# Optimization experiments

Hardware: AMD Instinct MI355X
Metric: run time of the kernel (lower is better)

The kernel has to match this reference:

```python
"""Hybrid bidirectional encoder block (1 layer), parallel head groups (Hymba-style).

The mixing sub-layer has one pre-RMSNorm, one combined input projection and one output
projection. The mixing width D_INNER = D_MODEL is split into two head groups:
  * group A (512 ch): 4 bidirectional mLSTM heads (head dim 128), chunkwise-parallel,
    exponential input gate, sigmoid forget gate, running-max stabiliser; one forward and
    one backward scan with separate i/f gate columns, the two directions summed.
  * group B (512 ch): bidirectional Hyena order-2 operator. Implicit per-channel filters of
    length L = SEQ are produced by an FFN with sine activations over sinusoidal position
    features times an exponential-decay window. The forward and backward filters are
    separate outputs, joined into one two-sided kernel and applied by FFT with zero padding
    to 2L. The gates come from width-3 centred convolved projections.
Each group output is RMS-normalised per head / channel group, then the groups are
concatenated and passed through a single output projection. The channel mixer is a dense
squared-ReLU MLP. Both sub-layers use sandwich RMSNorm (pre and post); the post-norm output
is added to the residual.

Inputs : x (BATCH, SEQ, D_MODEL) float32 plus parameters (see setup_inputs).
Output : (BATCH, SEQ, D_MODEL).
"""
import math
import jax, jax.numpy as jnp
from jax import lax

D_MODEL = 1024
BATCH = 4
SEQ = 4096
DEPTH = 1

D_INNER = D_MODEL
M_WIDTH = D_INNER // 2
M_HEADS = 4
M_HEAD_DIM = M_WIDTH // M_HEADS
H_WIDTH = D_INNER - M_WIDTH
H_GROUPS = 8
HYENA_ORDER = 2
N_DIR = 2
CHUNK = 128
FILTER_EMB = 33
FILTER_HIDDEN = 64
N_SIN = 3
DECAY_TARGET = 1e-2
FAST_DECAY_PCT = 0.3
SLOW_DECAY_PCT = 1.5
D_FF = 4 * D_MODEL
N_GATE = 2 * N_DIR * M_HEADS
EPS = 1e-6

OFF_MQ = 0
OFF_MK = OFF_MQ + M_WIDTH
OFF_HV = OFF_MK + M_WIDTH
OFF_HX1 = OFF_HV + H_WIDTH
OFF_HX2 = OFF_HX1 + H_WIDTH
N_CONV = OFF_HX2 + H_WIDTH
OFF_MV = N_CONV
OFF_MO = OFF_MV + M_WIDTH
OFF_GATE = OFF_MO + M_WIDTH
N_IN = OFF_GATE + N_GATE


def rms_norm(x, w):
    xf = x.astype(jnp.float32)
    y = xf * lax.rsqrt(jnp.mean(xf * xf, axis=-1, keepdims=True) + EPS)
    return (y * w.astype(jnp.float32)).astype(x.dtype)


def short_conv3(u, w, b):
    up = jnp.pad(u, ((0, 0), (1, 1), (0, 0)))
    return up[:, :-2] * w[0] + up[:, 1:-1] * w[1] + up[:, 2:] * w[2] + b


def mlstm_chunkwise(q, k, v, log_i, log_f):
    """One-direction stabilised mLSTM. q,k,v (B,H,S,D) f32; log_i, log_f (B,H,S).
    Returns (B,H,S,D) = (C_t q_t) / max(|n_t . q_t|, 1)."""
    B, H, S, D = q.shape
    L = CHUNK
    NC = S // L
    qc = q.reshape(B, H, NC, L, D)
    kc = k.reshape(B, H, NC, L, D)
    vc = v.reshape(B, H, NC, L, D)
    li = log_i.reshape(B, H, NC, L)
    bcum = jnp.cumsum(log_f.reshape(B, H, NC, L), axis=-1)
    g = bcum[..., -1]
    a = g[..., None] - bcum + li

    def step(carry, xs):
        C, n, m = carry
        k_c, v_c, a_c, g_c = xs
        m_new = jnp.maximum(g_c + m, jnp.max(a_c, axis=-1))
        decay = jnp.exp(g_c + m - m_new)
        w = jnp.exp(a_c - m_new[..., None])
        C_new = decay[..., None, None] * C + jnp.einsum('bhl,bhld,bhle->bhde', w, k_c, v_c)
        n_new = decay[..., None] * n + jnp.einsum('bhl,bhld->bhd', w, k_c)
        return (C_new, n_new, m_new), (C, n, m)

    init = (jnp.zeros((B, H, D, D), jnp.float32),
            jnp.zeros((B, H, D), jnp.float32),
            jnp.zeros((B, H), jnp.float32))
    xs = (jnp.moveaxis(kc, 2, 0), jnp.moveaxis(vc, 2, 0),
          jnp.moveaxis(a, 2, 0), jnp.moveaxis(g, 2, 0))
    _, (C_s, n_s, m_s) = lax.scan(step, init, xs)
    C_s = jnp.moveaxis(C_s, 0, 2)
    n_s = jnp.moveaxis(n_s, 0, 2)
    m_s = jnp.moveaxis(m_s, 0, 2)

    causal = jnp.tril(jnp.ones((L, L), dtype=bool))
    dmat = bcum[..., :, None] - bcum[..., None, :] + li[..., None, :]
    dmat = jnp.where(causal, dmat, -jnp.inf)
    inter_log = bcum + m_s[..., None]
    m_t = jnp.maximum(inter_log, jnp.max(dmat, axis=-1))
    wts = jnp.exp(dmat - m_t[..., None])
    s_qk = jnp.einsum('bhctd,bhcsd->bhcts', qc, kc) * wts
    inter_scale = jnp.exp(inter_log - m_t)
    num = (jnp.einsum('bhcts,bhcse->bhcte', s_qk, vc)
           + inter_scale[..., None] * jnp.einsum('bhctd,bhcde->bhcte', qc, C_s))
    den = s_qk.sum(-1) + inter_scale * jnp.einsum('bhctd,bhcd->bhct', qc, n_s)
    h = num / jnp.maximum(jnp.abs(den), jnp.exp(-m_t))[..., None]
    return h.reshape(B, H, S, D)


def hyena_filters(L, w1, b1, w2, b2, w3, b3, w4, freq):
    """Implicit filters (L, N_DIR, HYENA_ORDER, H_WIDTH) from positions 0..L-1."""
    bands = (FILTER_EMB - 1) // 2
    t = jnp.linspace(0.0, 1.0, L, dtype=jnp.float32)[:, None]
    t_resc = jnp.arange(L, dtype=jnp.float32)[:, None]
    ang = 2.0 * math.pi * t_resc / L
    f = jnp.linspace(1e-4, bands - 1, bands, dtype=jnp.float32)[None, :]
    z = jnp.concatenate([t, jnp.cos(f * ang), -jnp.sin(f * ang)], axis=-1)
    fr = freq.astype(jnp.float32)
    h = jnp.sin(fr[0] * (z @ w1.astype(jnp.float32) + b1.astype(jnp.float32)))
    h = jnp.sin(fr[1] * (h @ w2.astype(jnp.float32) + b2.astype(jnp.float32)))
    h = jnp.sin(fr[2] * (h @ w3.astype(jnp.float32) + b3.astype(jnp.float32)))
    h = (h @ w4.astype(jnp.float32)).reshape(L, N_DIR, HYENA_ORDER, H_WIDTH)
    max_decay = math.log(DECAY_TARGET) / FAST_DECAY_PCT
    min_decay = math.log(DECAY_TARGET) / SLOW_DECAY_PCT
    deltas = jnp.linspace(min_decay, max_decay, H_WIDTH, dtype=jnp.float32)
    window = jnp.exp(-t[:, :, None, None] * jnp.abs(deltas))
    return h * window


def two_sided_fft_conv(u, k_fwd, k_bwd, bias):
    """y_t = sum_{s<=t} k_fwd[t-s] u_s + sum_{s>t} k_bwd[s-t] u_s + bias*u_t.
    u (B,S,C) f32; k_fwd,k_bwd (S,C)."""
    S = u.shape[1]
    kern = jnp.concatenate([k_fwd, jnp.zeros_like(k_fwd[:1]), k_bwd[:0:-1]], axis=0)
    K = jnp.fft.rfft(kern, axis=0)
    U = jnp.fft.rfft(u, n=2 * S, axis=1)
    y = jnp.fft.irfft(U * K[None], n=2 * S, axis=1)[:, :S]
    return y + u * bias


def group_rms(u, n_groups, w):
    B, S, C = u.shape
    ug = u.reshape(B, S, n_groups, C // n_groups)
    ug = ug * lax.rsqrt(jnp.mean(ug * ug, axis=-1, keepdims=True) + EPS)
    return ug.reshape(B, S, C) * w.astype(jnp.float32)


def setup_inputs(seed: int = 0) -> dict:
    key = jax.random.key(seed)
    ks = jax.random.split(key, 32)
    f32 = jnp.float32
    nrm = lambda k, shape, scale: jax.random.normal(k, shape, f32) * scale
    gain = lambda k, n: 1.0 + 0.05 * jax.random.normal(k, (n,), f32)
    i_bias = nrm(ks[6], (M_HEADS,), 0.1)
    f_bias = jnp.linspace(3.0, 6.0, M_HEADS, dtype=f32) + nrm(ks[7], (M_HEADS,), 0.1)
    i_bias_b = nrm(ks[8], (M_HEADS,), 0.1)
    f_bias_b = jnp.linspace(3.0, 6.0, M_HEADS, dtype=f32) + nrm(ks[9], (M_HEADS,), 0.1)
    return {
        "x": jax.random.normal(ks[0], (BATCH, SEQ, D_MODEL), f32),
        "norm_mix_pre": gain(ks[1], D_MODEL),
        "norm_mix_post": gain(ks[2], D_MODEL),
        "norm_mlp_pre": gain(ks[3], D_MODEL),
        "norm_mlp_post": gain(ks[4], D_MODEL),
        "w_in": nrm(ks[5], (D_MODEL, N_IN), D_MODEL ** -0.5),
        "b_gates": jnp.concatenate([i_bias, f_bias, i_bias_b, f_bias_b]),
        "conv_w": nrm(ks[10], (3, N_CONV), 3 ** -0.5),
        "conv_b": nrm(ks[11], (N_CONV,), 0.02),
        "mlstm_norm_w": gain(ks[12], M_WIDTH),
        "hyena_norm_w": gain(ks[13], H_WIDTH),
        "filt_w1": nrm(ks[14], (FILTER_EMB, FILTER_HIDDEN), FILTER_EMB ** -0.5),
        "filt_b1": nrm(ks[15], (FILTER_HIDDEN,), 0.02),
        "filt_w2": nrm(ks[16], (FILTER_HIDDEN, FILTER_HIDDEN), FILTER_HIDDEN ** -0.5),
        "filt_b2": nrm(ks[17], (FILTER_HIDDEN,), 0.02),
        "filt_w3": nrm(ks[18], (FILTER_HIDDEN, FILTER_HIDDEN), FILTER_HIDDEN ** -0.5),
        "filt_b3": nrm(ks[19], (FILTER_HIDDEN,), 0.02),
        "filt_w4": nrm(ks[20], (FILTER_HIDDEN, N_DIR * HYENA_ORDER * H_WIDTH), FILTER_HIDDEN ** -0.5),
        "filt_freq": 1.0 + 0.05 * jax.random.normal(ks[21], (N_SIN, FILTER_HIDDEN), f32),
        "filt_bias": nrm(ks[22], (HYENA_ORDER, H_WIDTH), 0.1),
        "w_out": nrm(ks[23], (D_INNER, D_MODEL), D_INNER ** -0.5),
        "w_mlp_in": nrm(ks[24], (D_MODEL, D_FF), D_MODEL ** -0.5),
        "w_mlp_out": nrm(ks[25], (D_FF, D_MODEL), D_FF ** -0.5),
    }


def reference(x, norm_mix_pre, norm_mix_post, norm_mlp_pre, norm_mlp_post, w_in, b_gates,
              conv_w, conv_b, mlstm_norm_w, hyena_norm_w, filt_w1, filt_b1, filt_w2, filt_b2,
              filt_w3, filt_b3, filt_w4, filt_freq, filt_bias, w_out, w_mlp_in, w_mlp_out):
    B, S, _ = x.shape
    f32 = jnp.float32
    for _layer in range(DEPTH):
        hn = rms_norm(x, norm_mix_pre)
        proj = (hn @ w_in).astype(f32)
        cv = short_conv3(proj[..., :N_CONV], conv_w.astype(f32), conv_b.astype(f32))

        def heads(u):
            return u.reshape(B, S, M_HEADS, M_HEAD_DIM).transpose(0, 2, 1, 3)
        q = heads(jax.nn.silu(cv[..., OFF_MQ:OFF_MQ + M_WIDTH]))
        k = heads(jax.nn.silu(cv[..., OFF_MK:OFF_MK + M_WIDTH])) * (M_HEAD_DIM ** -0.5)
        v = heads(proj[..., OFF_MV:OFF_MV + M_WIDTH])
        o_gate = jax.nn.sigmoid(proj[..., OFF_MO:OFF_MO + M_WIDTH])
        gates = (proj[..., OFF_GATE:OFF_GATE + N_GATE] + b_gates.astype(f32)).transpose(0, 2, 1)
        gates = gates.reshape(B, 2 * N_DIR, M_HEADS, S)
        h_fwd = mlstm_chunkwise(q, k, v, gates[:, 0], jax.nn.log_sigmoid(gates[:, 1]))
        flip = lambda u: jnp.flip(u, axis=2)
        h_bwd = flip(mlstm_chunkwise(flip(q), flip(k), flip(v), flip(gates[:, 2]),
                                     flip(jax.nn.log_sigmoid(gates[:, 3]))))
        h_m = (h_fwd + h_bwd).transpose(0, 2, 1, 3).reshape(B, S, M_WIDTH) * o_gate
        y_m = group_rms(h_m, M_HEADS, mlstm_norm_w)

        filt = hyena_filters(S, filt_w1, filt_b1, filt_w2, filt_b2, filt_w3, filt_b3,
                             filt_w4, filt_freq)
        fb = filt_bias.astype(f32)
        z = cv[..., OFF_HV:OFF_HV + H_WIDTH]
        z = cv[..., OFF_HX1:OFF_HX1 + H_WIDTH] * two_sided_fft_conv(z, filt[:, 0, 0], filt[:, 1, 0], fb[0])
        z = cv[..., OFF_HX2:OFF_HX2 + H_WIDTH] * two_sided_fft_conv(z, filt[:, 0, 1], filt[:, 1, 1], fb[1])
        y_h = group_rms(z, H_GROUPS, hyena_norm_w)

        mix = jnp.concatenate([y_m, y_h], axis=-1).astype(x.dtype) @ w_out
        x = x + rms_norm(mix, norm_mix_post)

        hm = rms_norm(x, norm_mlp_pre)
        ff = jnp.square(jax.nn.relu(hm @ w_mlp_in)) @ w_mlp_out
        x = x + rms_norm(ff, norm_mlp_post)
    return x
```

## Files before the change

### kernel.hip

```cpp
#if defined(__HIP_DEVICE_COMPILE__)
#pragma clang attribute push(__attribute__((target("no-packed-fp32-ops"))), apply_to = function)
#endif
#include <hip/hip_runtime.h>
#include <hip/hip_cooperative_groups.h>
#include <cstdio>
namespace cg = cooperative_groups;

#ifndef MULTI_LAUNCH
#define MULTI_LAUNCH 0
#endif

typedef unsigned short u16;
using bf16x8 = __attribute__((ext_vector_type(8))) short;
using f32x16 = __attribute__((ext_vector_type(16))) float;
#define DI __device__ __forceinline__
#define MFMA(a, b, c) __builtin_amdgcn_mfma_f32_32x32x16_bf16((a), (b), (c), 0, 0, 0)

constexpr int SEQ = 4096, DM = 1024, NTOK = 16384, NIN = 3600, NINP = 3712, DFF = 4096;
constexpr float EPS = 1e-6f;
constexpr size_t MiB = 1u << 20;
constexpr size_t OFF_WINT = 0, OFF_WOUTT = 8 * MiB, OFF_W1T = 10 * MiB, OFF_W2T = 18 * MiB;
constexpr size_t OFF_XN = 26 * MiB, OFF_QA = 26 * MiB, OFF_KA = 42 * MiB;
constexpr size_t OFF_FILT = 58 * MiB, OFF_QKPRE = 90 * MiB, OFF_A2 = 90 * MiB;
constexpr size_t OFF_HYT = 122 * MiB, OFF_VT = 170 * MiB, OFF_OG = 186 * MiB, OFF_GATES = 202 * MiB;
// ... 136 lines not shown
DI void filter_unit(const Params& p, int unit, char* smem) {
  float* sz = (float*)smem;
  float* hA = sz + 8 * 33 + 8;
  float* hB = hA + 8 * 64;
  float* hT = hB + 8 * 64;
  const int tid = opaque_tid();
  const int l0 = unit * 8;
  for (int idx = tid; idx < 8 * 33; idx += 256) {
    const int pp = idx / 33, f = idx - pp * 33;
    const float l = (float)(l0 + pp);
    float v;
    if (f == 0) v = l / 4095.f;
    else {
      const int jb = (f - 1) & 15;
      const float fj = 1e-4f + (float)jb * ((15.f - 1e-4f) / 15.f);
      const float ang = 6.283185307179586f * l / 4096.f;
      v = (f <= 16) ? fcos(fj * ang) : -fsin(fj * ang);
    }
    sz[idx] = v;
  }
  const int o = tid & 63, pq = tid >> 6;
  {
    const float bb = p.filt_b1[o], fr = p.filt_freq[o];
    __syncthreads();
    float s0 = bb, s1 = bb;
#pragma unroll 1
    for (int f0 = 0; f0 < 33; f0 += 11) {
      float wc[11];
#pragma unroll
      for (int f = 0; f < 11; ++f) wc[f] = p.filt_w1[(f0 + f) * 64 + o];
#pragma unroll
      for (int f = 0; f < 11; ++f) { s0 += sz[pq * 33 + f0 + f] * wc[f]; s1 += sz[(pq + 4) * 33 + f0 + f] * wc[f]; }
    }
    hA[pq * 64 + o] = fsin(fr * s0);
    hA[(pq + 4) * 64 + o] = fsin(fr * s1);
  }
  {
    const float bb = p.filt_b2[o], fr = p.filt_freq[64 + o];
    __syncthreads();
    float s0 = bb, s1 = bb;
#pragma unroll 1
    for (int k0 = 0; k0 < 64; k0 += 16) {
      float wc[16];
#pragma unroll
      for (int k = 0; k < 16; ++k) wc[k] = p.filt_w2[(k0 + k) * 64 + o];
#pragma unroll
      for (int k = 0; k < 16; ++k) { s0 += hA[pq * 64 + k0 + k] * wc[k]; s1 += hA[(pq + 4) * 64 + k0 + k] * wc[k]; }
    }
    hB[pq * 64 + o] = fsin(fr * s0);
    hB[(pq + 4) * 64 + o] = fsin(fr * s1);
  }
  {
    const float bb = p.filt_b3[o], fr = p.filt_freq[128 + o];
    __syncthreads();
    float s0 = bb, s1 = bb;
#pragma unroll 1
    for (int k0 = 0; k0 < 64; k0 += 16) {
      float wc[16];
#pragma unroll
      for (int k = 0; k < 16; ++k) wc[k] = p.filt_w3[(k0 + k) * 64 + o];
#pragma unroll
      for (int k = 0; k < 16; ++k) { s0 += hB[pq * 64 + k0 + k] * wc[k]; s1 += hB[(pq + 4) * 64 + k0 + k] * wc[k]; }
    }
    hT[o * 8 + pq] = fsin(fr * s0);
    hT[o * 8 + pq + 4] = fsin(fr * s1);
  }
  __syncthreads();
  float* filt = (float*)(p.ws + OFF_FILT);
  const float min_decay = -3.0701134573253944f, max_decay = -15.350567286626973f;
#pragma unroll 1
  for (int cc = 0; cc < 8; ++cc) {
    const int col = tid + 256 * cc;
    float acc[8];
#pragma unroll
    for (int q = 0; q < 8; ++q) acc[q] = 0.f;
#pragma unroll 1
    for (int k0 = 0; k0 < 64; k0 += 16) {
      float wc[16];
#pragma unroll
      for (int k = 0; k < 16; ++k) wc[k] = p.filt_w4[(k0 + k) * 2048 + col];
#pragma unroll
      for (int k = 0; k < 16; ++k) {
        const float4 h0 = *(const float4*)(hT + (k0 + k) * 8);
        const float4 h1 = *(const float4*)(hT + (k0 + k) * 8 + 4);
        acc[0] += h0.x * wc[k]; acc[1] += h0.y * wc[k]; acc[2] += h0.z * wc[k]; acc[3] += h0.w * wc[k];
        acc[4] += h1.x * wc[k]; acc[5] += h1.y * wc[k]; acc[6] += h1.z * wc[k]; acc[7] += h1.w * wc[k];
      }
    }
    const int ch = col & 511;
    const float delta = fabsf(min_decay + (float)ch * ((max_decay - min_decay) / 511.f));
#pragma unroll
    for (int q = 0; q < 8; ++q) {
      const float t = (float)(l0 + q) / 4095.f;
      acc[q] *= expf(-t * delta);
    }
    float4* dst = (float4*)(filt + (size_t)col * 4096 + l0);
    dst[0] = make_float4(acc[0], acc[1], acc[2], acc[3]);
    dst[1] = make_float4(acc[4], acc[5], acc[6], acc[7]);
  }
  __syncthreads();
}

DI void phase0(const Params& p, char* smem) {
  const int tid = threadIdx.x, lane = tid & 63, wave = tid >> 6;
  const int U_W = 32, U_F = 512, U_X = 1024, U_T1 = 58 * 16, U_T2 = 256, U_T3 = 1024, U_T4 = 1024;
  const int total = U_W + U_F + U_X + U_T1 + U_T2 + U_T3 + U_T4;
  for (int u = blockIdx.x; u < total; u += gridDim.x) {
    int v = u;
    if (v < U_W) {
      const int idx = v * 256 + tid;
      if (idx < 8191) {
        const int lh = 31 - __clz(idx + 1);
        const int h = 1 << lh, jj = idx + 1 - h;
        float2* twp = (float2*)(p.ws + OFF_TW);
        const float ang = -3.14159265358979f * (float)jj / (float)h;
        twp[idx] = make_float2(cosf(ang), sinf(ang));
      }
      continue;
    }
    v -= U_W;
    if (v < U_F) { filter_unit(p, v, smem); continue; }
    v -= U_F;
    if (v < U_X) {
      u16* xn = (u16*)(p.ws + OFF_XN);
#pragma unroll 4
      for (int rr = 0; rr < 4; ++rr) {
        const int row = v * 16 + wave * 4 + rr;
        const float4* xr = (const float4*)(p.x + (size_t)row * DM);
        float4 xv[4];
        float ss = 0.f;
#pragma unroll
        for (int i = 0; i < 4; ++i) {
          xv[i] = xr[lane + 64 * i];
          ss += xv[i].x * xv[i].x + xv[i].y * xv[i].y + xv[i].z * xv[i].z + xv[i].w * xv[i].w;
        }
        ss = wave_sum(ss);
        const float rs = rsqrtf(ss * (1.f / DM) + EPS);
#pragma unroll
        for (int i = 0; i < 4; ++i) {
          const float4 w = ((const float4*)p.norm_mix_pre)[lane + 64 * i];
          ushort4 o;
          o.x = f2bf(xv[i].x * rs * w.x); o.y = f2bf(xv[i].y * rs * w.y); o.z = f2bf(xv[i].z * rs * w.z); o.w = f2bf(xv[i].w * rs * w.w);
          *(ushort4*)(xn + (size_t)row * DM + (lane + 64 * i) * 4) = o;
        }
      }
      continue;
    }
    v -= U_X;
    if (v < U_T1) { transpose_tile(p.w_in, DM, NIN, (u16*)(p.ws + OFF_WINT), v & 15, v >> 4, smem); continue; }
    v -= U_T1;
    if (v < U_T2) { transpose_tile(p.w_out, DM, DM, (u16*)(p.ws + OFF_WOUTT), v & 15, v >> 4, smem); continue; }
    v -= U_T2;
    if (v < U_T3) { transpose_tile(p.w_mlp_in, DM, DFF, (u16*)(p.ws + OFF_W1T), v & 15, v >> 4, smem); continue; }
    v -= U_T3;
    transpose_tile(p.w_mlp_out, DFF, DM, (u16*)(p.ws + OFF_W2T), v & 63, v >> 6, smem);
  }
}

DI void wave_lds_sync() { asm volatile("s_waitcnt lgkmcnt(0)" ::: "memory"); __builtin_amdgcn_wave_barrier(); }
template <int MODE>
DI void stage_tile_ns(const f32x16 (&acc)[4][2], char* wl, int lr, int hh) {
#pragma unroll
  for (int i = 0; i < 4; ++i)
#pragma unroll
    for (int j = 0; j < 2; ++j)
#pragma unroll
      for (int r = 0; r < 16; ++r) {
        float v = acc[i][j][r];
        if (MODE == 1) v = sigmoidf(v);
        if (MODE == 2) { v = fmaxf(v, 0.f); v = v * v; }
        *(u16*)(wl + (i * 32 + crow(r, hh)) * 128 + (j * 32 + lr) * 2) = f2bf(v);
      }
}
DI void stage_tile_sw(const f32x16 (&acc)[4][2], char* wl, int lr, int hh) {
#pragma unroll
  for (int i = 0; i < 4; ++i)
#pragma unroll
    for (int j = 0; j < 2; ++j)
#pragma unroll
      for (int r = 0; r < 16; ++r) *(u16*)(wl + (j * 32 + crow(r, hh)) * 256 + (i * 32 + lr) * 2) = f2bf(acc[i][j][r]);
}
DI void flush_tile_ns(const char* wl, u16* dst, size_t pitch, int lane) {
#pragma unroll 4
  for (int it = 0; it < 16; ++it) {
    const int q = lane + 64 * it, row = q >> 3, c8 = q & 7;
    *(uint4*)(dst + (size_t)row * pitch + c8 * 8) = *(const uint4*)(wl + row * 128 + c8 * 16);
  }
}

DI void phase1(const Params& p, char* smem) {
  const int tid = threadIdx.x, lane = tid & 63, wave = tid >> 6, wr = wave >> 1, wc = wave & 1, lr = lane & 31, hh = lane >> 5;
  const u16* xn = (const u16*)(p.ws + OFF_XN);
  const u16* wt = (const u16*)(p.ws + OFF_WINT);
  u16* qkpre = (u16*)(p.ws + OFF_QKPRE);
  u16* hyT = (u16*)(p.ws + OFF_HYT);
  u16* vT = (u16*)(p.ws + OFF_VT);
  u16* og = (u16*)(p.ws + OFF_OG);
  float* gates = (float*)(p.ws + OFF_GATES);
  const int ntn = 29, ntiles = tile_count(ntn);
  for (int id = blockIdx.x; id < ntiles; id += gridDim.x) {
    int mt, nt;
    tile_map(id, ntn, mt, nt);
    if (nt >= ntn) continue;
    const int m0 = mt * 256, n0 = nt * 128;
    f32x16 acc[4][2];
    const bool swap = (nt >= 8 && nt < 24);
    if (swap) gemm_core<true>(xn, wt, DM, m0, n0, smem, acc);
    else gemm_core<false>(xn, wt, DM, m0, n0, smem, acc);
    char* wl = smem + wave * 16384;
    if (!swap) {
      if (nt < 28) {
        if (nt < 8) stage_tile_ns<0>(acc, wl, lr, hh); else stage_tile_ns<1>(acc, wl, lr, hh);
        wave_lds_sync();
        const size_t row0 = (size_t)(m0 + wr * 128);
        if (nt < 8) flush_tile_ns(wl, qkpre + row0 * 1024 + n0 + wc * 64, 1024, lane);
        else flush_tile_ns(wl, og + row0 * 512 + (n0 - 3072) + wc * 64, 512, lane);
      } else {
#pragma unroll
        for (int i = 0; i < 4; ++i)
#pragma unroll
          for (int r = 0; r < 16; ++r) {
            const int row = m0 + wr * 128 + i * 32 + crow(r, hh);
            if (wc == 0 && lr < 16) gates[(size_t)row * 16 + lr] = acc[i][0][r];
          }
      }
    } else {
      stage_tile_sw(acc, wl, lr, hh);
      wave_lds_sync();
      const int mrow = m0 + wr * 128, b = mrow >> 12, t0 = mrow & 4095;
#pragma unroll 4
      for (int it = 0; it < 16; ++it) {
        const int q = lane + 64 * it, chl = q >> 4, c16 = q & 15;
        const int n = n0 + wc * 64 + chl;
        u16* dst;
        if (nt < 20) { const int cc = n - 1024, g = cc >> 9, ch = cc & 511; dst = hyT + ((size_t)((g * 4 + b) * 512 + ch)) * 4096; }
        else dst = vT + ((size_t)(b * 512 + (n - 2560))) * 4096;
        *(uint4*)(dst + t0 + c16 * 8) = *(const uint4*)(wl + chl * 256 + c16 * 16);
      }
    }
  }
}

DI void phase_qk(const Params& p, char* smem) {
  const int tid = opaque_tid();
  const int cg = tid & 31, rg = tid >> 5;
  const u16* qkpre = (const u16*)(p.ws + OFF_QKPRE);
  u16* qa = (u16*)(p.ws + OFF_QA);
  u16* ka = (u16*)(p.ws + OFF_KA);
  u16* kaT = (u16*)(p.ws + OFF_KAT);
  for (int u = blockIdx.x; u < 1024; u += gridDim.x) {
    const int ct = u & 3, tt = u >> 2;
    const int C0 = ct * 256 + cg * 8;
    const int Tb = tt * 64 + rg * 8;
    const int tb = Tb & 4095;
    float w0[8], w1[8], w2[8], cb[8];
    {
      const float4 a0 = *(const float4*)(p.conv_w + C0), a1 = *(const float4*)(p.conv_w + C0 + 4);
      const float4 b0 = *(const float4*)(p.conv_w + 2560 + C0), b1 = *(const float4*)(p.conv_w + 2560 + C0 + 4);
      const float4 c0 = *(const float4*)(p.conv_w + 5120 + C0), c1 = *(const float4*)(p.conv_w + 5120 + C0 + 4);
      const float4 d0 = *(const float4*)(p.conv_b + C0), d1 = *(const float4*)(p.conv_b + C0 + 4);
      w0[0] = a0.x; w0[1] = a0.y; w0[2] = a0.z; w0[3] = a0.w; w0[4] = a1.x; w0[5] = a1.y; w0[6] = a1.z; w0[7] = a1.w;
      w1[0] = b0.x; w1[1] = b0.y; w1[2] = b0.z; w1[3] = b0.w; w1[4] = b1.x; w1[5] = b1.y; w1[6] = b1.z; w1[7] = b1.w;
      w2[0] = c0.x; w2[1] = c0.y; w2[2] = c0.z; w2[3] = c0.w; w2[4] = c1.x; w2[5] = c1.y; w2[6] = c1.z; w2[7] = c1.w;
      cb[0] = d0.x; cb[1] = d0.y; cb[2] = d0.z; cb[3] = d0.w; cb[4] = d1.x; cb[5] = d1.y; cb[6] = d1.z; cb[7] = d1.w;
    }
    bf16x8 rows[10];
    const u16* src = qkpre + (size_t)Tb * 1024 + C0;
#pragma unroll
    for (int r = 0; r < 10; ++r) {
      const int t = tb + r - 1;
      bf16x8 z;
#pragma unroll
      for (int i = 0; i < 8; ++i) z[i] = 0;
      rows[r] = (t >= 0 && t <= 4095) ? *(const bf16x8*)(src + (ptrdiff_t)(r - 1) * 1024) : z;
    }
    const bool isk = C0 >= 512;
    bf16x8 tr[8];
#pragma unroll
    for (int r = 0; r < 8; ++r) {
      bf16x8 o;
#pragma unroll
      for (int i = 0; i < 8; ++i) {
        const float val = w0[i] * bf2f((u16)rows[r][i]) + w1[i] * bf2f((u16)rows[r + 1][i]) + w2[i] * bf2f((u16)rows[r + 2][i]) + cb[i];
        float sv = val * sigmoidf(val);
        if (isk) sv *= 0.08838834764831845f;
        o[i] = (short)f2bf(sv);
        tr[i][r] = o[i];
      }
      if (!isk) *(bf16x8*)(qa + (size_t)(Tb + r) * 512 + C0) = o;
      else *(bf16x8*)(ka + (size_t)(Tb + r) * 512 + (C0 - 512)) = o;
    }
    if (isk) {
      const int b = Tb >> 12;
#pragma unroll
      for (int i = 0; i < 8; ++i) *(bf16x8*)(kaT + ((size_t)(b * 512 + (C0 - 512) + i)) * 4096 + tb) = tr[i];
    }
  }
}

DI float lz(float v) { asm volatile("" : "+v"(v)); return v; }
DI float2 mk2(float a, float b) { return make_float2(a, b); }
DI float2 cmul(float2 a, float2 w) { return mk2(a.x * w.x - a.y * w.y, a.x * w.y + a.y * w.x); }
DI float2 cmulc(float2 a, float2 w) { return mk2(a.x * w.x + a.y * w.y, a.y * w.x - a.x * w.y); }
template <int NW, bool INV>
DI void r4_pass(float2* x, int tid, int q, const float2* __restrict__ t1, const float2* __restrict__ t2) {
  constexpr int NL = NW > 4 ? 4 : NW;
  constexpr int NB = NW > 4 ? 2 : 1;
  constexpr int CNT = 8 / NB;
#pragma unroll 1
  for (int bt = 0; bt < NB; ++bt) {
    float2 w1[NL], w2[NL];
#pragma unroll
    for (int n = 0; n < NL; ++n) { const int j = (tid + ((bt * CNT + n) << 8)) & (q - 1); w1[n] = t1[j]; w2[n] = t2[j]; }
    if (bt == 0) __syncthreads();
#pragma unroll(NL == 4 ? 4 : 2)
    for (int ii = 0; ii < CNT; ++ii) {
      const int k = tid + ((bt * CNT + ii) << 8);
      const int j = k & (q - 1);
      int base = ((k - j) << 2) + j;
      asm volatile("" : "+v"(base));
      const float2 ww1 = w1[ii % NL], ww2 = w2[ii % NL];
      const float2 x0 = x[base], x1 = x[base + q], x2 = x[base + 2 * q], x3 = x[base + 3 * q];
      if (!INV) {
        const float2 a0 = mk2(x0.x + x2.x, x0.y + x2.y);
        const float2 a1 = mk2(x1.x + x3.x, x1.y + x3.y);
        const float2 d02 = mk2(x0.x - x2.x, x0.y - x2.y);
        const float2 d13 = mk2(x1.y - x3.y, x3.x - x1.x);
        const float2 a2 = cmul(d02, ww1);
        const float2 a3 = cmul(d13, ww1);
        x[base] = mk2(a0.x + a1.x, a0.y + a1.y);
        x[base + q] = cmul(mk2(a0.x - a1.x, a0.y - a1.y), ww2);
        x[base + 2 * q] = mk2(a2.x + a3.x, a2.y + a3.y);
        x[base + 3 * q] = cmul(mk2(a2.x - a3.x, a2.y - a3.y), ww2);
      } else {
        const float2 b1 = cmulc(x1, ww2), b3 = cmulc(x3, ww2);
        const float2 a0 = mk2(x0.x + b1.x, x0.y + b1.y);
        const float2 a1 = mk2(x0.x - b1.x, x0.y - b1.y);
        const float2 a2 = mk2(x2.x + b3.x, x2.y + b3.y);
        const float2 a3 = mk2(x2.x - b3.x, x2.y - b3.y);
        const float2 c2 = cmulc(a2, ww1);
        const float2 c3t = cmulc(a3, ww1);
        const float2 c3 = mk2(-c3t.y, c3t.x);
        x[base] = mk2(a0.x + c2.x, a0.y + c2.y);
        x[base + 2 * q] = mk2(a0.x - c2.x, a0.y - c2.y);
        x[base + q] = mk2(a1.x + c3.x, a1.y + c3.y);
        x[base + 3 * q] = mk2(a1.x - c3.x, a1.y - c3.y);
      }
    }
  }
}
DI void r2_last(float2* x, int tid) {
#pragma unroll 4
  for (int i = 0; i < 16; ++i) {
    const int i0 = (tid + (i << 8)) << 1;
    const float2 a = x[i0], b = x[i0 + 1];
    x[i0] = mk2(a.x + b.x, a.y + b.y);
    x[i0 + 1] = mk2(a.x - b.x, a.y - b.y);
  }
}
DI void fft_fwd(float2* x, int tid, const float2* __restrict__ tw) {
  r4_pass<8, false>(x, tid, 2048, tw + 4095, tw + 2047);
  r4_pass<2, false>(x, tid, 512, tw + 1023, tw + 511);
  r4_pass<1, false>(x, tid, 128, tw + 255, tw + 127);
  r4_pass<1, false>(x, tid, 32, tw + 63, tw + 31);
  r4_pass<1, false>(x, tid, 8, tw + 15, tw + 7);
  r4_pass<1, false>(x, tid, 2, tw + 3, tw + 1);
  __syncthreads();
  r2_last(x, tid);
  __syncthreads();
}
DI void fft_inv(float2* x, int tid, const float2* __restrict__ tw) {
  __syncthreads();
  r2_last(x, tid);
  r4_pass<1, true>(x, tid, 2, tw + 3, tw + 1);
  r4_pass<1, true>(x, tid, 8, tw + 15, tw + 7);
  r4_pass<1, true>(x, tid, 32, tw + 63, tw + 31);
  r4_pass<1, true>(x, tid, 128, tw + 255, tw + 127);
  r4_pass<2, true>(x, tid, 512, tw + 1023, tw + 511);
  r4_pass<8, true>(x, tid, 2048, tw + 4095, tw + 2047);
  __syncthreads();
}

DI float hy_conv(const u16* __restrict__ pr, int t, float w0, float w1, float w2, float cb) {
  const float a = t > 0 ? bf2f(pr[t - 1]) : 0.f;
  const float b = bf2f(pr[t]);
  const float c = t < 4095 ? bf2f(pr[t + 1]) : 0.f;
  return w0 * a + w1 * b + w2 * c + cb;
}

DI void hy_conv4(const u16* __restrict__ pr, int t0, float w0, float w1, float w2, float cb, float (&o)[4]) {
  const ushort4 c = *(const ushort4*)(pr + t0);
  const float pm = t0 > 0 ? bf2f(pr[t0 - 1]) : 0.f;
  const float pn = t0 + 4 < 4096 ? bf2f(pr[t0 + 4]) : 0.f;
  const float x0 = bf2f(c.x), x1 = bf2f(c.y), x2 = bf2f(c.z), x3 = bf2f(c.w);
  o[0] = w0 * pm + w1 * x0 + w2 * x1 + cb;
  o[1] = w0 * x0 + w1 * x1 + w2 * x2 + cb;
  o[2] = w0 * x1 + w1 * x2 + w2 * x3 + cb;
  o[3] = w0 * x2 + w1 * x3 + w2 * pn + cb;
}

DI void hyena_unit(const Params& p, int ch, char* smem) {
  float2* buf = (float2*)smem;
  const int tid = opaque_tid();
  const u16* hyT = (const u16*)(p.ws + OFF_HYT);
  const float* filt = (const float*)(p.ws + OFF_FILT);
  float* z2T = (float*)(p.ws + OFF_Z2T);
  const float2* tw = (const float2*)(p.ws + OFF_TW);
  float2 Kr[32];
#pragma unroll 1
  for (int ord = 0; ord < 2; ++ord) {
    const float* kf = filt + (size_t)((0 * 2 + ord) * 512 + ch) * 4096;
    const float* kb = filt + (size_t)((1 * 2 + ord) * 512 + ch) * 4096;
    const float fb = p.filt_bias[ord * 512 + ch];
    __syncthreads();
#pragma unroll
    for (int g = 0; g < 4; ++g) {
      const int n0 = g * 1024 + tid * 4;
      float4 v = *(const float4*)(kf + n0);
      if (n0 == 0) v.x += fb;
      *(float4*)(buf + n0) = make_float4(v.x, 0.f, v.y, 0.f);
      *(float4*)(buf + n0 + 2) = make_float4(v.z, 0.f, v.w, 0.f);
      const float4 r = *(const float4*)(kb + 4092 - n0);
      const float e0 = (n0 == 0) ? 0.f : kb[4096 - n0];
      *(float4*)(buf + 4096 + n0) = make_float4(e0, 0.f, r.w, 0.f);
      *(float4*)(buf + 4096 + n0 + 2) = make_float4(r.z, 0.f, r.y, 0.f);
    }
    fft_fwd(buf, tid, tw);
#pragma unroll
    for (int j = 0; j < 32; ++j) {
      const float2 v = buf[tid + 256 * j];
      Kr[j] = make_float2(v.x * (1.f / 8192.f), v.y * (1.f / 8192.f));
    }
    const int gcol = 1024 + (1 + ord) * 512 + ch;
    const float gw0 = p.conv_w[gcol], gw1 = p.conv_w[2560 + gcol], gw2 = p.conv_w[5120 + gcol], gcb = p.conv_b[gcol];
    const int vcol = 1024 + ch;
    const float vw0 = p.conv_w[vcol], vw1 = p.conv_w[2560 + vcol], vw2 = p.conv_w[5120 + vcol], vcb = p.conv_b[vcol];
#pragma unroll 1
    for (int pr = 0; pr < 2; ++pr) {
      const int b0 = 2 * pr, b1 = 2 * pr + 1;
      __syncthreads();
      if (ord == 0) {
        const u16* u0 = hyT + ((size_t)((0 * 4 + b0) * 512 + ch)) * 4096;
        const u16* u1 = hyT + ((size_t)((0 * 4 + b1) * 512 + ch)) * 4096;
#pragma unroll
        for (int g = 0; g < 4; ++g) {
          const int t0 = g * 1024 + tid * 4;
          float a[4], b[4];
          hy_conv4(u0, t0, vw0, vw1, vw2, vcb, a);
          hy_conv4(u1, t0, vw0, vw1, vw2, vcb, b);
          *(float4*)(buf + t0) = make_float4(a[0], b[0], a[1], b[1]);
          *(float4*)(buf + t0 + 2) = make_float4(a[2], b[2], a[3], b[3]);
          *(float4*)(buf + 4096 + t0) = make_float4(0.f, 0.f, 0.f, 0.f);
          *(float4*)(buf + 4096 + t0 + 2) = make_float4(0.f, 0.f, 0.f, 0.f);
        }
      } else {
        const float* u0 = z2T + ((size_t)(b0 * 512 + ch)) * 4096;
        const float* u1 = z2T + ((size_t)(b1 * 512 + ch)) * 4096;
#pragma unroll
        for (int g = 0; g < 4; ++g) {
          const int t0 = g * 1024 + tid * 4;
          const float4 a = *(const float4*)(u0 + t0);
          const float4 b = *(const float4*)(u1 + t0);
          *(float4*)(buf + t0) = make_float4(a.x, b.x, a.y, b.y);
          *(float4*)(buf + t0 + 2) = make_float4(a.z, b.z, a.w, b.w);
          *(float4*)(buf + 4096 + t0) = make_float4(0.f, 0.f, 0.f, 0.f);
          *(float4*)(buf + 4096 + t0 + 2) = make_float4(0.f, 0.f, 0.f, 0.f);
        }
      }
      fft_fwd(buf, tid, tw);
#pragma unroll
      for (int j = 0; j < 32; ++j) {
        const float2 v = buf[tid + 256 * j];
        buf[tid + 256 * j] = make_float2(v.x * Kr[j].x - v.y * Kr[j].y, v.x * Kr[j].y + v.y * Kr[j].x);
      }
      fft_inv(buf, tid, tw);
      const u16* g0 = hyT + ((size_t)(((1 + ord) * 4 + b0) * 512 + ch)) * 4096;
      const u16* g1 = hyT + ((size_t)(((1 + ord) * 4 + b1) * 512 + ch)) * 4096;
      float* o0 = z2T + ((size_t)(b0 * 512 + ch)) * 4096;
      float* o1 = z2T + ((size_t)(b1 * 512 + ch)) * 4096;
#pragma unroll
      for (int g = 0; g < 4; ++g) {
        const int t0 = g * 1024 + tid * 4;
        const float4 y01 = *(const float4*)(buf + t0);
        const float4 y23 = *(const float4*)(buf + t0 + 2);
        float ga[4], gb[4];
        hy_conv4(g0, t0, gw0, gw1, gw2, gcb, ga);
        hy_conv4(g1, t0, gw0, gw1, gw2, gcb, gb);
        *(float4*)(o0 + t0) = make_float4(ga[0] * y01.x, ga[1] * y01.z, ga[2] * y23.x, ga[3] * y23.z);
        *(float4*)(o1 + t0) = make_float4(gb[0] * y01.y, gb[1] * y01.w, gb[2] * y23.y, gb[3] * y23.w);
      }
    }
  }
  __syncthreads();
}

DI void mlstm_local_unit(const Params& p, int u, char* smem) {
  float* s_gi = (float*)smem;
  float* s_lf = s_gi + 128;
  float* s_a = s_lf + 128;
  float* s_w = s_a + 128;
  const int tid = opaque_tid(), lane = tid & 63, wave = tid >> 6, lr = lane & 31, hh = lane >> 5;
  const int j = u & 31, dir = (u >> 5) & 1, bh = u >> 6, h = bh & 3, b = bh >> 2;
  const int T0 = b * 4096 + j * 128;
  const float* gates = (const float*)(p.ws + OFF_GATES);
  const u16* vT = (const u16*)(p.ws + OFF_VT);
  const u16* kaT = (const u16*)(p.ws + OFF_KAT);
  float* CL = p.out;
  float* nl = (float*)(p.ws + OFF_NL);
  float* mloc = (float*)(p.ws + OFF_MLOC);
  float* gsum = (float*)(p.ws + OFF_GSUM);
  __syncthreads();
  if (tid < 128) {
    const int T = T0 + tid;
    s_gi[tid] = gates[(size_t)T * 16 + dir * 8 + h] + p.b_gates[dir * 8 + h];
    s_lf[tid] = log_sigmoid(gates[(size_t)T * 16 + dir * 8 + 4 + h] + p.b_gates[dir * 8 + 4 + h]);
  }
  __syncthreads();
  float gtot = 0.f;
  if (tid < 128) {
    float pre = 0.f;
#pragma unroll 4
    for (int m = 0; m < 128; ++m) {
      const float v = s_lf[m];
      if (m < tid) pre += v;
      gtot += v;
    }
    s_a[tid] = (dir == 0) ? (gtot - pre - s_lf[tid] + s_gi[tid]) : (pre + s_gi[tid]);
  }
  __syncthreads();
  if (tid < 128) {
    float mx = -3.0e38f;
#pragma unroll 4
    for (int m = 0; m < 128; ++m) mx = fmaxf(mx, s_a[m]);
    s_w[tid] = expf(s_a[tid] - mx);
    if (tid == 0) { mloc[u] = mx; gsum[u] = gtot; }
  }
  __syncthreads();
  f32x16 acc[4];
#pragma unroll
  for (int d = 0; d < 4; ++d)
#pragma unroll
    for (int r = 0; r < 16; ++r) acc[d][r] = 0.f;
  const u16* vrow = vT + ((size_t)(bh * 128 + wave * 32 + lr)) * 4096 + j * 128 + hh * 8;
  const u16* kbase = kaT + ((size_t)(bh * 128 + lr)) * 4096 + j * 128 + hh * 8;
#pragma unroll 4
  for (int ks = 0; ks < 8; ++ks) {
    const bf16x8 av = *(const bf16x8*)(vrow + ks * 16);
    bf16x8 a;
#pragma unroll
    for (int i = 0; i < 8; ++i) a[i] = (short)f2bf(bf2f((u16)av[i]) * s_w[ks * 16 + hh * 8 + i]);
#pragma unroll
    for (int dt = 0; dt < 4; ++dt) {
      const bf16x8 bk = *(const bf16x8*)(kbase + (size_t)(dt * 32) * 4096 + ks * 16);
      acc[dt] = MFMA(a, bk, acc[dt]);
    }
  }
  float* dst = CL + (size_t)u * 16384;
#pragma unroll
  for (int dt = 0; dt < 4; ++dt)
#pragma unroll
    for (int r = 0; r < 16; ++r) dst[(wave * 32 + crow(r, hh)) * 128 + dt * 32 + lr] = acc[dt][r];
  if (tid < 128) {
    const u16* kr = kaT + ((size_t)(bh * 128 + tid)) * 4096 + j * 128;
    float s = 0.f;
#pragma unroll 2
    for (int l = 0; l < 128; l += 8) {
      const bf16x8 kv = *(const bf16x8*)(kr + l);
#pragma unroll
      for (int i = 0; i < 8; ++i) s += s_w[l + i] * bf2f((u16)kv[i]);
    }
    nl[(size_t)u * 128 + tid] = s;
  }
}

DI void scan_unit(const Params& p, int unit) {
  const int tid = opaque_tid();
  const int sc = unit >> 4, part = unit & 15, dir = sc & 1;
  float* CL = p.out;
  float* nl = (float*)(p.ws + OFF_NL);
  const float* mloc = (const float*)(p.ws + OFF_MLOC);
  const float* gsum = (const float*)(p.ws + OFF_GSUM);
  float* ms = (float*)(p.ws + OFF_MS);
  const int idx = part * 1024 + tid * 4;
  float4 C = make_float4(0.f, 0.f, 0.f, 0.f);
  float nst = 0.f, m = 0.f;
  const bool do_n = (part == 0) && (tid < 128);
  float4 pf[4];
#pragma unroll
  for (int q = 0; q < 4; ++q) {
    const int jj = dir ? 31 - q : q;
    pf[q] = *(const float4*)(CL + (size_t)(sc * 32 + jj) * 16384 + idx);
  }
#pragma unroll 1
  for (int c0 = 0; c0 < 32; c0 += 4) {
#pragma unroll
    for (int q = 0; q < 4; ++q) {
      const int c = c0 + q;
      const int jj = dir ? 31 - c : c;
      const int u = sc * 32 + jj;
      const float4 cl = pf[q];
      *(float4*)(CL + (size_t)u * 16384 + idx) = C;
      if (c + 4 < 32) {
        const int j2 = dir ? 31 - (c + 4) : (c + 4);
        pf[q] = *(const float4*)(CL + (size_t)(sc * 32 + j2) * 16384 + idx);
      }
      const float g = gsum[u], ml = mloc[u];
      const float mn = fmaxf(g + m, ml);
      const float dec = expf(g + m - mn), scl = expf(ml - mn);
      C.x = dec * C.x + scl * cl.x; C.y = dec * C.y + scl * cl.y; C.z = dec * C.z + scl * cl.z; C.w = dec * C.w + scl * cl.w;
      if (do_n) {
        const float nv = nl[(size_t)u * 128 + tid];
        nl[(size_t)u * 128 + tid] = nst;
        nst = dec * nst + scl * nv;
      }
      if (part == 0 && tid == 0) ms[u] = m;
      m = mn;
    }
  }
}

template <int DIR>
DI void mlstm_dir(const Params& p, int bh, int j, char* smem, f32x16 (&hs)[4]) {
  float* s_gi = (float*)smem;
  float* s_lf = s_gi + 128;
  float* s_bc = s_lf + 128;
  float* s_r = s_bc + 128;
  float* s_al = s_r + 128;
  float* s_fl = s_al + 128;
  float* s_is = s_fl + 128;
  const int tid = opaque_tid(), lane = tid & 63, wave = tid >> 6, lr = lane & 31, hh = lane >> 5;
  u16* Pl = (u16*)(smem + 4096) + wave * (32 * 136);
  const int h = bh & 3, b = bh >> 2;
  const int T0 = b * 4096 + j * 128;
  const float* gates = (const float*)(p.ws + OFF_GATES);
  const u16* qa = (const u16*)(p.ws + OFF_QA);
  const u16* ka = (const u16*)(p.ws + OFF_KA);
  const u16* vT = (const u16*)(p.ws + OFF_VT);
  const float* CS = p.out;
  const float* ns = (const float*)(p.ws + OFF_NL);
  const float* ms = (const float*)(p.ws + OFF_MS);
  u16* A2 = (u16*)(p.ws + OFF_A2);
  bf16x8 ones;
#pragma unroll
  for (int i = 0; i < 8; ++i) ones[i] = (short)0x3F80;
  const u16* qrow = qa + (size_t)(T0 + wave * 32 + lr) * 512 + h * 128 + hh * 8;
  const int u = (bh * 2 + DIR) * 32 + j;
  const float msu = ms[u];
  __syncthreads();
  if (tid < 128) {
    const int T = T0 + tid;
    s_gi[tid] = gates[(size_t)T * 16 + DIR * 8 + h] + p.b_gates[DIR * 8 + h];
    s_lf[tid] = log_sigmoid(gates[(size_t)T * 16 + DIR * 8 + 4 + h] + p.b_gates[DIR * 8 + 4 + h]);
  }
  __syncthreads();
  if (tid < 128) {
    float a = 0.f;
#pragma unroll 4
    for (int m = 0; m < 128; ++m) {
      const bool in = (DIR == 0) ? (m <= tid) : (m >= tid);
      a += in ? s_lf[m] : 0.f;
    }
    s_bc[tid] = a;
    s_r[tid] = s_gi[tid] - a;
  }
  __syncthreads();
  if (tid < 128) {
    float cm = -3.0e38f;
#pragma unroll 4
    for (int m = 0; m < 128; ++m) {
      const bool in = (DIR == 0) ? (m <= tid) : (m >= tid);
      cm = in ? fmaxf(cm, s_r[m]) : cm;
    }
    const float bc = s_bc[tid];
    const float mt = bc + fmaxf(msu, cm);
    s_al[tid] = bc - mt;
    s_fl[tid] = expf(-mt);
    s_is[tid] = expf(bc + msu - mt);
  }
  __syncthreads();
// ... 532 lines not shown
```

Measured before the change: 1.260 ms.

## Fuse last FFT stages into swizzled radix-8 tail with vectorized LDS access

Replaces the final radix-4 (q=2) pass and the radix-2 pass of the 8192-point shared-memory FFT with one radix-8 tail that reads and writes eight contiguous complex values as float4 loads. The q=32 and q=8 passes now use an XOR-swizzled LDS index so the vectorized tail avoids bank conflicts. This removes one LDS pass and one barrier per FFT direction. In exchange it adds index arithmetic in the middle passes and hand-derived butterfly code whose ordering must match exactly.

Measured after the change: 1.235 ms. About the same (-1.9%).

```diff
diff --git a/kernel.hip b/kernel.hip
--- a/kernel.hip
+++ b/kernel.hip
@@ -462,7 +462,8 @@
 DI float2 mk2(float a, float b) { return make_float2(a, b); }
 DI float2 cmul(float2 a, float2 w) { return mk2(a.x * w.x - a.y * w.y, a.x * w.y + a.y * w.x); }
 DI float2 cmulc(float2 a, float2 w) { return mk2(a.x * w.x + a.y * w.y, a.y * w.x - a.x * w.y); }
-template <int NW, bool INV>
+DI int lx(int idx) { const int sw = (idx >> 5) & 3; return idx ^ (sw << 3) ^ (sw << 1); }
+template <int NW, bool INV, bool INLX = false, bool OUTLX = false>
 DI void r4_pass(float2* x, int tid, int q, const float2* __restrict__ t1, const float2* __restrict__ t2) {
   constexpr int NL = NW > 4 ? 4 : NW;
   constexpr int NB = NW > 4 ? 2 : 1;
@@ -480,7 +481,9 @@
       int base = ((k - j) << 2) + j;
       asm volatile("" : "+v"(base));
       const float2 ww1 = w1[ii % NL], ww2 = w2[ii % NL];
-      const float2 x0 = x[base], x1 = x[base + q], x2 = x[base + 2 * q], x3 = x[base + 3 * q];
+      const int i0_ = INLX ? lx(base) : base, i1_ = INLX ? lx(base + q) : base + q, i2_ = INLX ? lx(base + 2 * q) : base + 2 * q, i3_ = INLX ? lx(base + 3 * q) : base + 3 * q;
+      const int o0_ = OUTLX ? lx(base) : base, o1_ = OUTLX ? lx(base + q) : base + q, o2_ = OUTLX ? lx(base + 2 * q) : base + 2 * q, o3_ = OUTLX ? lx(base + 3 * q) : base + 3 * q;
+      const float2 x0 = x[i0_], x1 = x[i1_], x2 = x[i2_], x3 = x[i3_];
       if (!INV) {
         const float2 a0 = mk2(x0.x + x2.x, x0.y + x2.y);
         const float2 a1 = mk2(x1.x + x3.x, x1.y + x3.y);
@@ -488,10 +491,10 @@
         const float2 d13 = mk2(x1.y - x3.y, x3.x - x1.x);
         const float2 a2 = cmul(d02, ww1);
         const float2 a3 = cmul(d13, ww1);
-        x[base] = mk2(a0.x + a1.x, a0.y + a1.y);
-        x[base + q] = cmul(mk2(a0.x - a1.x, a0.y - a1.y), ww2);
-        x[base + 2 * q] = mk2(a2.x + a3.x, a2.y + a3.y);
-        x[base + 3 * q] = cmul(mk2(a2.x - a3.x, a2.y - a3.y), ww2);
+        x[o0_] = mk2(a0.x + a1.x, a0.y + a1.y);
+        x[o1_] = cmul(mk2(a0.x - a1.x, a0.y - a1.y), ww2);
+        x[o2_] = mk2(a2.x + a3.x, a2.y + a3.y);
+        x[o3_] = cmul(mk2(a2.x - a3.x, a2.y - a3.y), ww2);
       } else {
         const float2 b1 = cmulc(x1, ww2), b3 = cmulc(x3, ww2);
         const float2 a0 = mk2(x0.x + b1.x, x0.y + b1.y);
@@ -501,40 +504,83 @@
         const float2 c2 = cmulc(a2, ww1);
         const float2 c3t = cmulc(a3, ww1);
         const float2 c3 = mk2(-c3t.y, c3t.x);
-        x[base] = mk2(a0.x + c2.x, a0.y + c2.y);
-        x[base + 2 * q] = mk2(a0.x - c2.x, a0.y - c2.y);
-        x[base + q] = mk2(a1.x + c3.x, a1.y + c3.y);
-        x[base + 3 * q] = mk2(a1.x - c3.x, a1.y - c3.y);
-      }
-    }
-  }
-}
-DI void r2_last(float2* x, int tid) {
-#pragma unroll 4
-  for (int i = 0; i < 16; ++i) {
-    const int i0 = (tid + (i << 8)) << 1;
-    const float2 a = x[i0], b = x[i0 + 1];
-    x[i0] = mk2(a.x + b.x, a.y + b.y);
-    x[i0 + 1] = mk2(a.x - b.x, a.y - b.y);
+        x[o0_] = mk2(a0.x + c2.x, a0.y + c2.y);
+        x[o2_] = mk2(a0.x - c2.x, a0.y - c2.y);
+        x[o1_] = mk2(a1.x + c3.x, a1.y + c3.y);
+        x[o3_] = mk2(a1.x - c3.x, a1.y - c3.y);
+      }
+    }
+  }
+}
+template <bool INV>
+DI void r8_tail(float2* x, int tid) {
+  const float R = 0.70710678118654752f;
+#pragma unroll 2
+  for (int i = 0; i < 4; ++i) {
+    const int G = tid + (i << 8);
+    const int sw = (G >> 2) & 3;
+    const int blk = (G << 3) ^ (sw << 3);
+    float4* p0 = (float4*)(x + blk + ((0 ^ sw) << 1));
+    float4* p1 = (float4*)(x + blk + ((1 ^ sw) << 1));
+    float4* p2 = (float4*)(x + blk + ((2 ^ sw) << 1));
+    float4* p3 = (float4*)(x + blk + ((3 ^ sw) << 1));
+    const float4 v0 = *p0, v1 = *p1, v2 = *p2, v3 = *p3;
+    float2 e0 = make_float2(v0.x, v0.y), e1 = make_float2(v0.z, v0.w), e2 = make_float2(v1.x, v1.y), e3 = make_float2(v1.z, v1.w);
+    float2 e4 = make_float2(v2.x, v2.y), e5 = make_float2(v2.z, v2.w), e6 = make_float2(v3.x, v3.y), e7 = make_float2(v3.z, v3.w);
+    if (!INV) {
+      const float2 s0 = mk2(e0.x + e4.x, e0.y + e4.y), d0 = mk2(e0.x - e4.x, e0.y - e4.y);
+      const float2 s1 = mk2(e1.x + e5.x, e1.y + e5.y), t1 = mk2(e1.x - e5.x, e1.y - e5.y);
+      const float2 s2 = mk2(e2.x + e6.x, e2.y + e6.y), t2 = mk2(e2.x - e6.x, e2.y - e6.y);
+      const float2 s3 = mk2(e3.x + e7.x, e3.y + e7.y), t3 = mk2(e3.x - e7.x, e3.y - e7.y);
+      const float2 d1 = mk2((t1.x + t1.y) * R, (t1.y - t1.x) * R);
+      const float2 d2 = mk2(t2.y, -t2.x);
+      const float2 d3 = mk2((t3.y - t3.x) * R, -(t3.x + t3.y) * R);
+      const float2 a0 = mk2(s0.x + s2.x, s0.y + s2.y), a2 = mk2(s0.x - s2.x, s0.y - s2.y);
+      const float2 a1 = mk2(s1.x + s3.x, s1.y + s3.y), u3 = mk2(s1.x - s3.x, s1.y - s3.y);
+      const float2 a3 = mk2(u3.y, -u3.x);
+      const float2 a4 = mk2(d0.x + d2.x, d0.y + d2.y), a6 = mk2(d0.x - d2.x, d0.y - d2.y);
+      const float2 a5 = mk2(d1.x + d3.x, d1.y + d3.y), u7 = mk2(d1.x - d3.x, d1.y - d3.y);
+      const float2 a7 = mk2(u7.y, -u7.x);
+      *p0 = make_float4(a0.x + a1.x, a0.y + a1.y, a0.x - a1.x, a0.y - a1.y);
+      *p1 = make_float4(a2.x + a3.x, a2.y + a3.y, a2.x - a3.x, a2.y - a3.y);
+      *p2 = make_float4(a4.x + a5.x, a4.y + a5.y, a4.x - a5.x, a4.y - a5.y);
+      *p3 = make_float4(a6.x + a7.x, a6.y + a7.y, a6.x - a7.x, a6.y - a7.y);
+    } else {
+      const float2 z0 = mk2(e0.x + e1.x, e0.y + e1.y), z1 = mk2(e0.x - e1.x, e0.y - e1.y);
+      const float2 z2 = mk2(e2.x + e3.x, e2.y + e3.y), z3 = mk2(e2.x - e3.x, e2.y - e3.y);
+      const float2 z4 = mk2(e4.x + e5.x, e4.y + e5.y), z5 = mk2(e4.x - e5.x, e4.y - e5.y);
+      const float2 z6 = mk2(e6.x + e7.x, e6.y + e7.y), z7 = mk2(e6.x - e7.x, e6.y - e7.y);
+      const float2 b3 = mk2(-z3.y, z3.x), b7 = mk2(-z7.y, z7.x);
+      const float2 y0 = mk2(z0.x + z2.x, z0.y + z2.y), y2 = mk2(z0.x - z2.x, z0.y - z2.y);
+      const float2 y1 = mk2(z1.x + b3.x, z1.y + b3.y), y3 = mk2(z1.x - b3.x, z1.y - b3.y);
+      const float2 y4 = mk2(z4.x + z6.x, z4.y + z6.y), y6 = mk2(z4.x - z6.x, z4.y - z6.y);
+      const float2 y5 = mk2(z5.x + b7.x, z5.y + b7.y), y7 = mk2(z5.x - b7.x, z5.y - b7.y);
+      const float2 c4 = y4;
+      const float2 c5 = mk2((y5.x - y5.y) * R, (y5.x + y5.y) * R);
+      const float2 c6 = mk2(-y6.y, y6.x);
+      const float2 c7 = mk2(-(y7.x + y7.y) * R, (y7.x - y7.y) * R);
+      *p0 = make_float4(y0.x + c4.x, y0.y + c4.y, y1.x + c5.x, y1.y + c5.y);
+      *p1 = make_float4(y2.x + c6.x, y2.y + c6.y, y3.x + c7.x, y3.y + c7.y);
+      *p2 = make_float4(y0.x - c4.x, y0.y - c4.y, y1.x - c5.x, y1.y - c5.y);
+      *p3 = make_float4(y2.x - c6.x, y2.y - c6.y, y3.x - c7.x, y3.y - c7.y);
+    }
   }
 }
 DI void fft_fwd(float2* x, int tid, const float2* __restrict__ tw) {
   r4_pass<8, false>(x, tid, 2048, tw + 4095, tw + 2047);
   r4_pass<2, false>(x, tid, 512, tw + 1023, tw + 511);
   r4_pass<1, false>(x, tid, 128, tw + 255, tw + 127);
-  r4_pass<1, false>(x, tid, 32, tw + 63, tw + 31);
-  r4_pass<1, false>(x, tid, 8, tw + 15, tw + 7);
-  r4_pass<1, false>(x, tid, 2, tw + 3, tw + 1);
-  __syncthreads();
-  r2_last(x, tid);
+  r4_pass<1, false, false, true>(x, tid, 32, tw + 63, tw + 31);
+  r4_pass<1, false, true, true>(x, tid, 8, tw + 15, tw + 7);
+  __syncthreads();
+  r8_tail<false>(x, tid);
   __syncthreads();
 }
 DI void fft_inv(float2* x, int tid, const float2* __restrict__ tw) {
   __syncthreads();
-  r2_last(x, tid);
-  r4_pass<1, true>(x, tid, 2, tw + 3, tw + 1);
-  r4_pass<1, true>(x, tid, 8, tw + 15, tw + 7);
-  r4_pass<1, true>(x, tid, 32, tw + 63, tw + 31);
+  r8_tail<true>(x, tid);
+  r4_pass<1, true, true, true>(x, tid, 8, tw + 15, tw + 7);
+  r4_pass<1, true, true, false>(x, tid, 32, tw + 63, tw + 31);
   r4_pass<1, true>(x, tid, 128, tw + 255, tw + 127);
   r4_pass<2, true>(x, tid, 512, tw + 1023, tw + 511);
   r4_pass<8, true>(x, tid, 2048, tw + 4095, tw + 2047);
```
